# Kernel tuning notes

Hardware: AMD Instinct MI355X
Metric: run time of the kernel (lower is better)

## Reference

```python
"""Hybrid YOCO-style decoder trunk: MoBA block-sparse attention layer(s) first, then stick-breaking attention layer(s) that read one shared K/V.

Each layer runs three post-norm (DeepNorm) sub-layers, each modulated by an adaLN shift/scale/gate computed from c:
  half-step SwiGLU FFN -> token mixer -> half-step SwiGLU FFN   (macaron, residual weight 1/2 on the FFNs)
  x <- LayerNorm(alpha * x + w * (1 + gate) * f(x * (1 + scale) + shift))
Inputs : x (BATCH, SEQ, D_MODEL) float32, c (BATCH, D_MODEL) float32, plus weights.
Output : (BATCH, SEQ, D_MODEL).
"""
import jax, jax.numpy as jnp
from jax import lax

D_MODEL = 1024
BATCH = 32
SEQ = 2048
DEPTH = 2

N_HEADS = 8
HEAD_DIM = D_MODEL // N_HEADS
ROT_DIM = HEAD_DIM // 4
ROPE_THETA = 500000.0
D_FF = ((8 * D_MODEL // 3 + 255) // 256) * 256
MOBA_BLOCK = 256
MOBA_TOPK = 3
MOBA_Q_CHUNK = 64
SB_Q_BLOCK = 128
N_A_LAYERS = DEPTH // 2
N_B_LAYERS = DEPTH - N_A_LAYERS
DEEPNORM_ALPHA = (2.0 * DEPTH) ** 0.25
DEEPNORM_BETA = (8.0 * DEPTH) ** -0.25
LN_EPS = 1e-5
N_SUB = 3
NEG_INF = -1e30


def layer_norm(x, g, b):
    xf = x.astype(jnp.float32)
    mu = jnp.mean(xf, axis=-1, keepdims=True)
    var = jnp.mean(jnp.square(xf - mu), axis=-1, keepdims=True)
    return ((xf - mu) * lax.rsqrt(var + LN_EPS) * g.astype(jnp.float32) + b.astype(jnp.float32)).astype(x.dtype)


def modulate(x, shift, scale):
    return x * (1.0 + scale[:, None, :]) + shift[:, None, :]


def post_norm_residual(x, y, gate, weight, g, b):
    return layer_norm(DEEPNORM_ALPHA * x + weight * (1.0 + gate[:, None, :]) * y, g, b)


def swiglu(h, w_in, w_out):
    g, u = jnp.split(h @ w_in, 2, axis=-1)
    return (jax.nn.silu(g) * u) @ w_out


def split_heads(t):
    b, s, _ = t.shape
    return t.reshape(b, s, N_HEADS, HEAD_DIM).transpose(0, 2, 1, 3)


def merge_heads(t):
    b, h, s, d = t.shape
    return t.transpose(0, 2, 1, 3).reshape(b, s, h * d)


def partial_rotary(t, pos):
    half = ROT_DIM // 2
    inv_freq = jnp.power(ROPE_THETA, -jnp.arange(half, dtype=jnp.float32) * 2.0 / ROT_DIM)
    ang = pos.astype(jnp.float32)[:, None] * inv_freq[None, :]
    cos = jnp.cos(ang)[None, None]
    sin = jnp.sin(ang)[None, None]
    tr = t[..., :ROT_DIM].astype(jnp.float32)
    t1, t2 = tr[..., :half], tr[..., half:]
    rot = jnp.concatenate([t1 * cos - t2 * sin, t2 * cos + t1 * sin], axis=-1).astype(t.dtype)
    return jnp.concatenate([rot, t[..., ROT_DIM:]], axis=-1)


def _moba_one_sequence(q_b, kb_b, vb_b, idx_b, k_own_b, v_own_b, own_mask, scale):
    h, qc, n_sel = idx_b.shape
    heads = jnp.arange(h)[:, None, None]
    kg = kb_b[heads, idx_b]
    vg = vb_b[heads, idx_b]
    s_sel = jnp.einsum('hqd,hqjkd->hqjk', q_b, kg).reshape(h, qc, -1).astype(jnp.float32) * scale
    s_own = jnp.einsum('hqd,hkd->hqk', q_b, k_own_b).astype(jnp.float32) * scale
    s_own = jnp.where(own_mask[None], s_own, NEG_INF)
    p = jax.nn.softmax(jnp.concatenate([s_sel, s_own], axis=-1), axis=-1).astype(vg.dtype)
    n_k = n_sel * MOBA_BLOCK
    p_sel = p[..., :n_k].reshape(h, qc, n_sel, MOBA_BLOCK)
    p_own = p[..., n_k:]
    return (jnp.einsum('hqjk,hqjkd->hqd', p_sel, vg)
            + jnp.einsum('hqk,hkd->hqd', p_own, v_own_b))


def moba_attention(q, k, v):
    '''MoBA: each query gates fully-past 256-blocks by q . mean(k_block), keeps top-min(3, #past) blocks
    plus its own block (causal inside), and attends over the gathered keys/values. q,k,v (B,H,S,dh).'''
    b, h, s, dh = q.shape
    scale = dh ** -0.5
    n_full = s // MOBA_BLOCK
    kbar = k[:, :, :n_full * MOBA_BLOCK].reshape(b, h, n_full, MOBA_BLOCK, dh).astype(jnp.float32).mean(axis=3)
    outs = []
    for t0 in range(0, s, MOBA_Q_CHUNK):
        cur = t0 // MOBA_BLOCK
        own_lo = cur * MOBA_BLOCK
        own_hi = min(own_lo + MOBA_BLOCK, s)
        q_c = q[:, :, t0:t0 + MOBA_Q_CHUNK]
        k_own = k[:, :, own_lo:own_hi]
        v_own = v[:, :, own_lo:own_hi]
        own_mask = (own_lo + jnp.arange(own_hi - own_lo))[None, :] <= (t0 + jnp.arange(MOBA_Q_CHUNK))[:, None]
        n_sel = min(MOBA_TOPK, cur)
        if n_sel == 0:
            sc = jnp.einsum('bhqd,bhkd->bhqk', q_c, k_own).astype(jnp.float32) * scale
            p = jax.nn.softmax(jnp.where(own_mask[None, None], sc, NEG_INF), axis=-1).astype(v.dtype)
            outs.append(jnp.einsum('bhqk,bhkd->bhqd', p, v_own))
        else:
            gate = jnp.einsum('bhqd,bhnd->bhqn', q_c.astype(jnp.float32), kbar[:, :, :cur])
            _, idx = lax.top_k(gate, n_sel)
            kb = k[:, :, :cur * MOBA_BLOCK].reshape(b, h, cur, MOBA_BLOCK, dh)
            vb = v[:, :, :cur * MOBA_BLOCK].reshape(b, h, cur, MOBA_BLOCK, dh)
            o = lax.map(lambda a: _moba_one_sequence(a[0], a[1], a[2], a[3], a[4], a[5], own_mask, scale),
                        (q_c, kb, vb, idx, k_own, v_own))
            outs.append(o)
    return jnp.concatenate(outs, axis=2)


def stick_breaking_attention(q, k, v):
    '''Stick-breaking: beta = sigmoid(q.k/sqrt(d)), A[t,s] = beta[t,s] prod_{s<j<t}(1-beta[t,j]), s<t only.
    q (B,H,S,dh); k, v (B,H,S,dh) shared.'''
    b, h, s, dh = q.shape
    scale = dh ** -0.5
    outs = []
    for t0 in range(0, s, SB_Q_BLOCK):
        t1 = t0 + SB_Q_BLOCK
        z = jnp.einsum('bhqd,bhkd->bhqk', q[:, :, t0:t1], k[:, :, :t1]).astype(jnp.float32) * scale
        strict = jnp.arange(t1)[None, :] < (t0 + jnp.arange(SB_Q_BLOCK))[:, None]
        log_keep = jnp.where(strict, jax.nn.log_sigmoid(-z), 0.0)
        log_after = lax.cumsum(log_keep, axis=3, reverse=True) - log_keep
        w = jnp.where(strict, jnp.exp(jax.nn.log_sigmoid(z) + log_after), 0.0)
        outs.append(jnp.einsum('bhqk,bhkd->bhqd', w.astype(v.dtype), v[:, :, :t1]))
    return jnp.concatenate(outs, axis=2)


def setup_inputs(seed: int = 0) -> dict:
    key = jax.random.key(seed)
    ks = jax.random.split(key, 14)
    d, f = D_MODEL, D_FF
    nrm = jax.random.normal
    return {
        'x': nrm(ks[0], (BATCH, SEQ, d), jnp.float32),
        'c': nrm(ks[1], (BATCH, d), jnp.float32),
        'w_ada': nrm(ks[2], (DEPTH, d, 3 * N_SUB * d), jnp.float32) * (0.1 * d ** -0.5),
        'b_ada': nrm(ks[3], (DEPTH, 3 * N_SUB * d), jnp.float32) * 0.01,
        'ln_g': 1.0 + 0.02 * nrm(ks[4], (DEPTH, N_SUB, d), jnp.float32),
        'ln_b': 0.02 * nrm(ks[5], (DEPTH, N_SUB, d), jnp.float32),
        'w_ffn_in': nrm(ks[6], (DEPTH, 2, d, 2 * f), jnp.float32) * d ** -0.5,
        'w_ffn_out': nrm(ks[7], (DEPTH, 2, f, d), jnp.float32) * (f ** -0.5 * DEEPNORM_BETA),
        'w_qkv_a': nrm(ks[8], (N_A_LAYERS, d, 3 * d), jnp.float32) * d ** -0.5,
        'w_q_b': nrm(ks[9], (N_B_LAYERS, d, d), jnp.float32) * d ** -0.5,
        'w_kv_ada': nrm(ks[10], (d, 2 * d), jnp.float32) * (0.1 * d ** -0.5),
        'b_kv_ada': nrm(ks[11], (2 * d,), jnp.float32) * 0.01,
        'w_kv_b': nrm(ks[12], (d, 2 * d), jnp.float32) * d ** -0.5,
        'w_o': nrm(ks[13], (DEPTH, d, d), jnp.float32) * (d ** -0.5 * DEEPNORM_BETA),
    }


def reference(x, c, w_ada, b_ada, ln_g, ln_b, w_ffn_in, w_ffn_out, w_qkv_a, w_q_b,
              w_kv_ada, b_kv_ada, w_kv_b, w_o):
    b, s, d = x.shape
    pos = jnp.arange(s)
    cond = jax.nn.silu(c)
    k_sh = None
    v_sh = None
    for l in range(DEPTH):
        if l == N_A_LAYERS:
            kv_mod = (cond @ w_kv_ada + b_kv_ada).reshape(b, 2, d)
            kv = modulate(x, kv_mod[:, 0], kv_mod[:, 1]) @ w_kv_b
            k_sh, v_sh = jnp.split(kv, 2, axis=-1)
            k_sh = split_heads(k_sh)
            v_sh = split_heads(v_sh)
        mod = (cond @ w_ada[l] + b_ada[l]).reshape(b, 3 * N_SUB, d)
        h = modulate(x, mod[:, 0], mod[:, 1])
        x = post_norm_residual(x, swiglu(h, w_ffn_in[l, 0], w_ffn_out[l, 0]), mod[:, 2], 0.5, ln_g[l, 0], ln_b[l, 0])
        h = modulate(x, mod[:, 3], mod[:, 4])
        if l < N_A_LAYERS:
            q, k, v = jnp.split(h @ w_qkv_a[l], 3, axis=-1)
            q = partial_rotary(split_heads(q), pos)
            k = partial_rotary(split_heads(k), pos)
            y = moba_attention(q, k, split_heads(v))
        else:
            q = split_heads(h @ w_q_b[l - N_A_LAYERS])
            y = stick_breaking_attention(q, k_sh, v_sh)
        y = merge_heads(y) @ w_o[l]
        x = post_norm_residual(x, y, mod[:, 5], 1.0, ln_g[l, 1], ln_b[l, 1])
        h = modulate(x, mod[:, 6], mod[:, 7])
        x = post_norm_residual(x, swiglu(h, w_ffn_in[l, 1], w_ffn_out[l, 1]), mod[:, 8], 0.5, ln_g[l, 2], ln_b[l, 2])
    return x
```

## Files before the change

### kernel.hip

```cpp
#include <hip/hip_runtime.h>
#include <hip/hip_cooperative_groups.h>
#include <cstdio>
namespace cg = cooperative_groups;

#define LAS __attribute__((address_space(3)))
#define DI __device__ __forceinline__
typedef unsigned short bf16_t;
typedef short bf16x8 __attribute__((ext_vector_type(8)));
typedef short s16x4 __attribute__((ext_vector_type(4)));
typedef float f32x4 __attribute__((ext_vector_type(4)));
typedef float f32x2 __attribute__((ext_vector_type(2)));
typedef float f32x16 __attribute__((ext_vector_type(16)));
typedef unsigned u32x4 __attribute__((ext_vector_type(4)));
typedef unsigned u32x2 __attribute__((ext_vector_type(2)));
typedef __bf16 bf16x2_t __attribute__((ext_vector_type(2)));

constexpr int T_TOK = 65536, DM = 1024, DFF = 2816, SEQ = 2048, NB = 32, NH = 8;
constexpr float DN_ALPHA = 1.4142135623730951f;
constexpr float LN_EPS = 1e-5f;

constexpr size_t WS_WIN   = 0;
constexpr size_t WS_WOUT  = WS_WIN  + 4ull * 5632 * 1024 * 2;
constexpr size_t WS_WQKV  = WS_WOUT + 4ull * 1024 * 2816 * 2;
constexpr size_t WS_WQB   = WS_WQKV + 3072ull * 1024 * 2;
constexpr size_t WS_WKVB  = WS_WQB  + 1024ull * 1024 * 2;
constexpr size_t WS_WO    = WS_WKVB + 2048ull * 1024 * 2;
constexpr size_t WS_MOD   = WS_WO   + 2ull * 1024 * 1024 * 2;
constexpr size_t WS_KVMOD = WS_MOD  + 2ull * 32 * 9216 * 4;
constexpr size_t WS_ROT   = WS_KVMOD + 32ull * 2048 * 4;
constexpr size_t WS_KPART = WS_ROT  + 2ull * 2048 * 16 * 4;
constexpr size_t WS_HB    = WS_KPART + 256ull * 2 * 1024 * 4;
constexpr size_t WS_QB    = WS_HB   + (size_t)T_TOK * DM * 2;
constexpr size_t WS_KB    = WS_QB   + (size_t)T_TOK * DM * 2;
constexpr size_t WS_VT    = WS_KB   + (size_t)T_TOK * DM * 2;
constexpr size_t WS_ACT   = WS_VT   + (size_t)T_TOK * DM * 2;
constexpr size_t WS_END   = WS_ACT  + (size_t)T_TOK * DFF * 2;

struct Params {
    const float* x; const float* c; const float* w_ada; const float* b_ada; const float* ln_g; const float* ln_b;
    const float* w_ffn_in; const float* w_ffn_out; const float* w_qkv_a; const float* w_q_b; const float* w_kv_ada; const float* b_kv_ada;
    const float* w_kv_b; const float* w_o; float* out; unsigned char* ws;
};

DI int opaque_tid() { int t = threadIdx.x; asm volatile("" : "+v"(t)); return t; }
DI int opaque_bid() { int t = blockIdx.x; asm volatile("" : "+s"(t)); return t; }
DI unsigned pk2(float a, float b) { f32x2 v = {a, b}; bf16x2_t r = __builtin_convertvector(v, bf16x2_t); return __builtin_bit_cast(unsigned, r); }
DI float bf2f(short s) { return __uint_as_float(((unsigned)(unsigned short)s) << 16); }

namespace pg8 {
constexpr int BM = 256, BK = 64, HALF = 128, HTB = HALF * BK * 2, STAGE_BYTES = 8 * HTB, NXCD = 8, WGM = 8;
DI int lds_byte(int r, int c) { const int st = (r >> 4) * 2 + (c >> 5), rr = r & 15, cc = c & 31, ob = rr * 64 + cc * 2; return st * 1024 + (ob ^ (((ob >> 9) & 1) << 5)); }
DI void stage_rc(int b, int& R, int& C) { const int st = b / 1024, sb = b % 1024, swz = sb ^ (((sb >> 9) & 1) << 5); R = (st >> 1) * 16 + swz / 64; C = (st & 1) * 32 + (swz % 64) / 2; }
DI int perm32(int rho) { const int n = rho >> 4, i = rho & 15; return 8 * (i >> 2) + 4 * n + (i & 3); }

struct Unit { int pm, pn; };
struct Gemm { const bf16_t* A; const bf16_t* Bt; int M, N, K; };

struct StaticOrder {
    int nM, nN, nwg, G, c;
    DI void init(int M, int N, int G_, int c_) { nM = M / BM; nN = N / BM; nwg = nM * nN; G = G_; c = c_; }
    DI bool next(int i, Unit& u) const {
        const long L = (long)i * G + c; if (L >= nwg) return false;
        int wgid = (int)L; { const int q = nwg / NXCD, r = nwg % NXCD, xcd = wgid % NXCD, off = wgid / NXCD; wgid = (xcd < r ? xcd * (q + 1) : r * (q + 1) + (xcd - r) * q) + off; }
        const int nig = WGM * nN, gid = wgid / nig, fm = gid * WGM, gsz = (nM - fm) < WGM ? (nM - fm) : WGM;
        u.pm = fm + ((wgid % nig) % gsz); u.pn = (wgid % nig) / gsz; return true;
    }
};


struct EpiZ {
    static constexpr bool PERM = false;
    const float* res; float* out; const float* gate; float w;
    DI void operator()(const f32x4 (&acc)[2][2][4][2], const Unit& u, int wr, int wc, int fr, int fq) const {
        const int row0 = u.pm * BM + wr * 64 + fr, col0 = u.pn * BM + wc * 32 + 4 * fq;
        const float* gp = gate + (size_t)(u.pm >> 3) * 9216 + col0;
        f32x4 cf[2][2];
#pragma unroll
        for (int bj = 0; bj < 2; ++bj)
#pragma unroll
            for (int n = 0; n < 2; ++n) { const f32x4 g = *(const f32x4*)(gp + bj * HALF + n * 16); cf[bj][n] = (g + 1.0f) * w; }
#pragma unroll
        for (int ai = 0; ai < 2; ++ai)
#pragma unroll
            for (int m = 0; m < 4; ++m) { const size_t off = (size_t)(row0 + ai * HALF + m * 16) * DM + col0;
#pragma unroll
                for (int bj = 0; bj < 2; ++bj)
#pragma unroll
                    for (int n = 0; n < 2; ++n) { const f32x4 rs = *(const f32x4*)(res + off + bj * HALF + n * 16);
                        *(f32x4*)(out + off + bj * HALF + n * 16) = rs * DN_ALPHA + cf[bj][n] * acc[ai][bj][m][n]; }
                asm volatile("" ::: "memory"); }
    }
};
struct EpiSwiglu {
    static constexpr bool PERM = true;
    bf16_t* O;
    DI void operator()(const f32x4 (&acc)[2][2][4][2], const Unit& u, int wr, int wc, int fr, int fq) const {
        const int row0 = u.pm * BM + wr * 64 + fr, col0 = u.pn * HALF + wc * 32 + 8 * fq;
#pragma unroll
        for (int ai = 0; ai < 2; ++ai)
#pragma unroll
            for (int m = 0; m < 4; ++m) {
                float a[8];
#pragma unroll
                for (int n = 0; n < 2; ++n)
#pragma unroll
                    for (int j = 0; j < 4; ++j) { const float g = acc[ai][0][m][n][j], uu = acc[ai][1][m][n][j];
                        a[n * 4 + j] = g * __builtin_amdgcn_rcpf(1.0f + __expf(-g)) * uu; }
                u32x4 w; w.x = pk2(a[0], a[1]); w.y = pk2(a[2], a[3]); w.z = pk2(a[4], a[5]); w.w = pk2(a[6], a[7]);
                *(u32x4*)(O + (size_t)(row0 + ai * HALF + m * 16) * DFF + col0) = w; }
    }
};
struct EpiBf16 {
    static constexpr bool PERM = true;
    bf16_t* O; int ldc;
    DI void operator()(const f32x4 (&acc)[2][2][4][2], const Unit& u, int wr, int wc, int fr, int fq) const {
        const int row0 = u.pm * BM + wr * 64 + fr, col0 = u.pn * BM + wc * 32 + 8 * fq;
#pragma unroll
        for (int ai = 0; ai < 2; ++ai)
#pragma unroll
            for (int m = 0; m < 4; ++m) { bf16_t* rowp = O + (size_t)(row0 + ai * HALF + m * 16) * ldc + col0;
#pragma unroll
                for (int bj = 0; bj < 2; ++bj) { const f32x4 v0 = acc[ai][bj][m][0], v1 = acc[ai][bj][m][1];
                    u32x4 w; w.x = pk2(v0[0], v0[1]); w.y = pk2(v0[2], v0[3]); w.z = pk2(v1[0], v1[1]); w.w = pk2(v1[2], v1[3]);
                    *(u32x4*)(rowp + bj * HALF) = w; } }
    }
};
struct EpiQKRot {
    static constexpr bool PERM = true;
    bf16_t* Q; bf16_t* K; const float* rot; float* kpart;
    DI void operator()(const f32x4 (&acc)[2][2][4][2], const Unit& u, int wr, int wc, int fr, int fq) const {
        const int row0 = u.pm * BM + wr * 64 + fr; const int isk = (u.pn >= 4) ? 1 : 0; const int cc = (u.pn - 4 * isk) * BM;
        bf16_t* base = isk ? K : Q; const int col0 = cc + wc * 32 + 8 * fq;
        f32x4 cs[2][2];
#pragma unroll
        for (int bj = 0; bj < 2; ++bj)
#pragma unroll
            for (int n = 0; n < 2; ++n) cs[bj][n] = (f32x4){0.f, 0.f, 0.f, 0.f};
#pragma unroll
        for (int ai = 0; ai < 2; ++ai)
#pragma unroll
            for (int m = 0; m < 4; ++m) { const int row = row0 + ai * HALF + m * 16; const int pos = row & (SEQ - 1);
                f32x4 c0 = {1.f, 1.f, 1.f, 1.f}, c1 = c0, s0 = {0.f, 0.f, 0.f, 0.f}, s1 = s0;
                if (wc == 0) { const float* rp = rot + pos * 16 + 8 * (fq & 1); c0 = *(const f32x4*)rp; c1 = *(const f32x4*)(rp + 4); s0 = *(const f32x4*)(rp + 2048 * 16); s1 = *(const f32x4*)(rp + 2048 * 16 + 4);
                    if (fq < 2) { s0 = -s0; s1 = -s1; } }
#pragma unroll
                for (int bj = 0; bj < 2; ++bj) { f32x4 v0 = acc[ai][bj][m][0], v1 = acc[ai][bj][m][1];
                    if (wc == 0) { f32x4 p0, p1;
#pragma unroll
                        for (int j = 0; j < 4; ++j) { p0[j] = __shfl_xor(v0[j], 32); p1[j] = __shfl_xor(v1[j], 32); }
                        v0 = v0 * c0 + p0 * s0; v1 = v1 * c1 + p1 * s1; }
                    cs[bj][0] += v0; cs[bj][1] += v1;
                    u32x4 w; w.x = pk2(v0[0], v0[1]); w.y = pk2(v0[2], v0[3]); w.z = pk2(v1[0], v1[1]); w.w = pk2(v1[2], v1[3]);
                    *(u32x4*)(base + (size_t)row * DM + col0 + bj * HALF) = w; } }
        if (isk) {
#pragma unroll
            for (int bj = 0; bj < 2; ++bj)
#pragma unroll
                for (int n = 0; n < 2; ++n) { f32x4 v = cs[bj][n];
#pragma unroll
                    for (int j = 0; j < 4; ++j) { float t = v[j]; t += __shfl_xor(t, 1); t += __shfl_xor(t, 2); t += __shfl_xor(t, 4); t += __shfl_xor(t, 8); v[j] = t; }
                    if (fr == 0) *(f32x4*)(kpart + (size_t)(u.pm * 2 + wr) * DM + col0 + bj * HALF + 4 * n) = v; }
        }
    }
};

template <class Epi, class Sched>
DI void gemm_phase(LAS unsigned char* lds, const Gemm g, const Sched& S, const Epi& E) {
    const int tid = opaque_tid(), wid = __builtin_amdgcn_readfirstlane(tid >> 6), lane = tid & 63, wr = wid >> 2, wc = wid & 3, fr = lane & 15, fq = lane >> 4;
    const int K = g.K, nt = K / BK;
    unsigned voffA[2], voffB[2];
#pragma unroll
    for (int i = 0; i < 2; ++i) { int R, C; stage_rc(tid * 16 + i * 8192, R, C); const int Rb = Epi::PERM ? ((R & ~31) + perm32(R & 31)) : R;
        voffA[i] = (unsigned)(R * K + C) * 2u; voffB[i] = (unsigned)(Rb * K + C) * 2u; }
    const size_t kstep = (size_t)(BK * 2);
    const size_t hstep = (size_t)HALF * K * 2;
    const size_t tstep = 2 * hstep;
    const unsigned ldsw = (unsigned)wid * 1024u;
    const int aoff = lds_byte(wr * 64 + fr, fq * 8), boff = lds_byte(wc * 32 + fr, fq * 8);
#define PG8_SA(b, h) (((b) * 2 + (h)) * HTB)
#define PG8_SB(b, h) ((4 + (b) * 2 + (h)) * HTB)
#define PG8_STAGE(bufoff, gbase, voff) do { _Pragma("unroll") for (int _i = 0; _i < 2; ++_i) \
        __builtin_amdgcn_global_load_lds((const unsigned*)((const char*)(gbase) + (voff)[_i]), (LAS unsigned*)(lds + (bufoff) + ldsw + _i * 8192), 16, 0, 0); } while (0)
#define PG8_LDA(dst, b, h) do { _Pragma("unroll") for (int m = 0; m < 4; ++m) _Pragma("unroll") for (int k = 0; k < 2; ++k) dst[m][k] = *(const LAS bf16x8*)(lds + PG8_SA(b, h) + aoff + m * 2048 + k * 1024); } while (0)
#define PG8_LDB(dst, b, h) do { _Pragma("unroll") for (int n = 0; n < 2; ++n) _Pragma("unroll") for (int k = 0; k < 2; ++k) dst[n][k] = *(const LAS bf16x8*)(lds + PG8_SB(b, h) + boff + n * 2048 + k * 1024); } while (0)
#define PG8_MMA(ai, bj, At, Bt) do { __builtin_amdgcn_s_setprio(1); _Pragma("unroll") for (int m = 0; m < 4; ++m) _Pragma("unroll") for (int n = 0; n < 2; ++n) _Pragma("unroll") for (int k = 0; k < 2; ++k) \
        acc[ai][bj][m][n] = __builtin_amdgcn_mfma_f32_16x16x32_bf16(Bt[n][k], At[m][k], acc[ai][bj][m][n], 0, 0, 0); __builtin_amdgcn_s_setprio(0); } while (0)
#define PG8_WAIT_V(n) asm volatile("s_waitcnt vmcnt(" #n ")" ::: "memory")
#define PG8_WAIT_L(n) asm volatile("s_waitcnt lgkmcnt(" #n ")" ::: "memory")
#define PG8_BAR __builtin_amdgcn_s_barrier()
#define PG8_SCHED __builtin_amdgcn_sched_barrier(0)
    Unit cur, nxt; int ui = 0;
    if (!S.next(0, cur)) return;
    f32x4 acc[2][2][4][2];
#pragma unroll
    for (int a = 0; a < 2; ++a)
#pragma unroll
        for (int b = 0; b < 2; ++b)
#pragma unroll
            for (int m = 0; m < 4; ++m)
#pragma unroll
                for (int n = 0; n < 2; ++n) acc[a][b][m][n] = (f32x4){0.f, 0.f, 0.f, 0.f};
    bf16x8 At[4][2], B0[2][2], B1[2][2];
    const char* cA = (const char*)g.A + (size_t)cur.pm * tstep; const char* cB = (const char*)g.Bt + (size_t)cur.pn * tstep;
    PG8_STAGE(PG8_SB(0, 0), cB, voffB); PG8_STAGE(PG8_SA(0, 0), cA, voffA); PG8_STAGE(PG8_SB(0, 1), cB + hstep, voffB); PG8_STAGE(PG8_SA(0, 1), cA + hstep, voffA);
    if (wr == 1) PG8_BAR;
    PG8_WAIT_V(4); PG8_BAR;
    PG8_STAGE(PG8_SB(1, 0), cB + kstep, voffB); PG8_STAGE(PG8_SA(1, 0), cA + kstep, voffA); PG8_STAGE(PG8_SB(1, 1), cB + hstep + kstep, voffB);
    PG8_WAIT_V(6); PG8_BAR;
    for (;;) {
        const bool has_next = S.next(ui + 1, nxt);
        const char* nA = has_next ? (const char*)g.A + (size_t)nxt.pm * tstep : cA; const char* nB = has_next ? (const char*)g.Bt + (size_t)nxt.pn * tstep : cB;
        for (int t = 0; t < nt; t += 2) {
            const bool last = (t == nt - 2);
            const char* a1 = cA + (size_t)(t + 1) * kstep;
            const char* a2 = last ? nA : cA + (size_t)(t + 2) * kstep; const char* b2 = last ? nB : cB + (size_t)(t + 2) * kstep;
            const char* a3 = a2 + kstep; const char* b3 = b2 + kstep;
            PG8_LDB(B0, 0, 0); PG8_SCHED; PG8_LDA(At, 0, 0); PG8_STAGE(PG8_SA(1, 1), a1 + hstep, voffA);
            PG8_WAIT_L(8); PG8_BAR; PG8_WAIT_L(0); PG8_MMA(0, 0, At, B0); PG8_BAR; PG8_SCHED;
            PG8_LDB(B1, 0, 1); PG8_STAGE(PG8_SB(0, 0), b2, voffB);
            PG8_BAR; PG8_WAIT_L(0); PG8_MMA(0, 1, At, B1); PG8_BAR;
            PG8_LDA(At, 0, 1); PG8_STAGE(PG8_SA(0, 0), a2, voffA);
            PG8_BAR; PG8_WAIT_L(0); PG8_MMA(1, 0, At, B0); PG8_BAR; PG8_SCHED;
            PG8_STAGE(PG8_SB(0, 1), b2 + hstep, voffB);
            PG8_WAIT_V(6); PG8_BAR; PG8_MMA(1, 1, At, B1); PG8_BAR;
            PG8_LDB(B0, 1, 0); PG8_SCHED; PG8_LDA(At, 1, 0); PG8_STAGE(PG8_SA(0, 1), a2 + hstep, voffA);
            PG8_WAIT_L(8); PG8_BAR; PG8_WAIT_L(0); PG8_MMA(0, 0, At, B0); PG8_BAR; PG8_SCHED;
            PG8_LDB(B1, 1, 1); PG8_STAGE(PG8_SB(1, 0), b3, voffB);
            PG8_BAR; PG8_WAIT_L(0); PG8_MMA(0, 1, At, B1); PG8_BAR;
            PG8_LDA(At, 1, 1); PG8_STAGE(PG8_SA(1, 0), a3, voffA);
            PG8_BAR; PG8_WAIT_L(0); PG8_MMA(1, 0, At, B0); PG8_BAR; PG8_SCHED;
            PG8_STAGE(PG8_SB(1, 1), b3 + hstep, voffB);
            PG8_WAIT_V(6); PG8_BAR; PG8_MMA(1, 1, At, B1); PG8_BAR;
        }
        E(acc, cur, wr, wc, fr, fq);
        if (!has_next) break;
#pragma unroll
        for (int a = 0; a < 2; ++a)
#pragma unroll
            for (int b = 0; b < 2; ++b)
#pragma unroll
                for (int m = 0; m < 4; ++m)
#pragma unroll
                    for (int n = 0; n < 2; ++n) acc[a][b][m][n] = (f32x4){0.f, 0.f, 0.f, 0.f};
        cur = nxt; cA = nA; cB = nB; ++ui;
    }
    PG8_WAIT_V(0);
    if (wr == 0) PG8_BAR;
    PG8_BAR;
#undef PG8_SA
#undef PG8_SB
#undef PG8_STAGE
#undef PG8_LDA
#undef PG8_LDB
#undef PG8_MMA
#undef PG8_WAIT_V
#undef PG8_WAIT_L
#undef PG8_BAR
#undef PG8_SCHED
}
}

DI int crow(int reg, int h) { return (reg & 3) + 8 * (reg >> 2) + 4 * h; }

DI void transpose_tile(LAS float* tile, const float* __restrict__ src, bf16_t* __restrict__ dst, int K, int N, int mode, int tk, int tn) {
    const int t = opaque_tid(), k0 = tk * 64, n0 = tn * 64;
    { const int r = t >> 4, c4 = (t & 15) * 4;
#pragma unroll
      for (int rr = 0; rr < 2; ++rr) { const f32x4 v = *(const f32x4*)(src + (size_t)(k0 + r + 32 * rr) * N + n0 + c4);
          LAS float* tp = tile + (r + 32 * rr) * 65 + c4; tp[0] = v[0]; tp[1] = v[1]; tp[2] = v[2]; tp[3] = v[3]; } }
    __syncthreads();
    { const int n = t >> 3, k8 = (t & 7) * 8; float a[8];
#pragma unroll
      for (int i = 0; i < 8; ++i) a[i] = tile[(k8 + i) * 65 + n];
      int nn = n0 + n, drow = nn;
      if (mode == 1) { const int up = nn >= DFF ? 1 : 0; const int c = nn - up * DFF; drow = (c >> 7) * 256 + up * 128 + (c & 127); }
      u32x4 w; w.x = pk2(a[0], a[1]); w.y = pk2(a[2], a[3]); w.z = pk2(a[4], a[5]); w.w = pk2(a[6], a[7]);
      *(u32x4*)(dst + (size_t)drow * K + k0 + k8) = w; }
    __syncthreads();
}

DI void sincos_d(float ang, float& cs, float& sn) {
    const double x = (double)ang; const double n = __builtin_rint(x * 0.63661977236758134308); const double y = x - n * 1.57079632679489661923; const double y2 = y * y;
    double s = -1.0 / 39916800.0; s = s * y2 + 1.0 / 362880.0; s = s * y2 - 1.0 / 5040.0; s = s * y2 + 1.0 / 120.0; s = s * y2 - 1.0 / 6.0; s = s * y2 + 1.0; s = s * y;
    double c = 1.0 / 479001600.0; c = c * y2 - 1.0 / 3628800.0; c = c * y2 + 1.0 / 40320.0; c = c * y2 - 1.0 / 720.0; c = c * y2 + 1.0 / 24.0; c = c * y2 - 0.5; c = c * y2 + 1.0;
    const int q = ((int)n) & 3;
    const double cc = (q == 0) ? c : (q == 1) ? -s : (q == 2) ? -c : s;
    const double ss = (q == 0) ? s : (q == 1) ? c : (q == 2) ? -s : -c;
    cs = (float)cc; sn = (float)ss;
}

DI void prep_phase(const Params& p, LAS unsigned char* lds) {
    const int t = opaque_tid(), wave = t >> 6, lane = t & 63, r = lane & 31, hh = lane >> 5; const int bid = opaque_bid();
    float* MOD = (float*)(p.ws + WS_MOD); float* KVMOD = (float*)(p.ws + WS_KVMOD); float* ROT = (float*)(p.ws + WS_ROT);
    const int gw = bid * 8 + wave;
    for (int mt = gw; mt < 640; mt += gridDim.x * 8) {
        const int gc0 = mt * 32; const float* W; int ldw; const float* bias; float* dst; int dstride;
        if (gc0 < 18432) { const int l = gc0 >= 9216 ? 1 : 0; const int j0 = gc0 - l * 9216; W = p.w_ada + (size_t)l * 1024 * 9216 + j0; ldw = 9216; bias = p.b_ada + l * 9216 + j0; dst = MOD + (size_t)l * 32 * 9216 + j0; dstride = 9216; }
        else { const int j0 = gc0 - 18432; W = p.w_kv_ada + j0; ldw = 2048; bias = p.b_kv_ada + j0; dst = KVMOD + j0; dstride = 2048; }
        f32x16 acc;
#pragma unroll
        for (int i = 0; i < 16; ++i) acc[i] = 0.f;
        const float* cp = p.c + r * 1024 + hh; const float* wp = W + (size_t)hh * ldw + r;
#pragma unroll 8
        for (int it = 0; it < 512; ++it) { const float cv = cp[2 * it]; const float a = cv / (1.0f + __expf(-cv)); const float bv = wp[(size_t)(2 * it) * ldw];
            acc = __builtin_amdgcn_mfma_f32_32x32x2f32(a, bv, acc, 0, 0, 0); }
        const float bb = bias[r];
#pragma unroll
        for (int reg = 0; reg < 16; ++reg) dst[(size_t)crow(reg, hh) * dstride + r] = acc[reg] + bb;
    }
    { const int gt = (gridDim.x - 1 - bid) * 512 + t;
      if (gt < 2048 * 16) { const int pos = gt >> 4, i = gt & 15; const float invf = __builtin_amdgcn_exp2f(-(float)i * (18.931568569324174f / 16.0f));
          const float ang = (float)pos * invf; float cs, sn; sincos_d(ang, cs, sn); ROT[gt] = cs; ROT[2048 * 16 + gt] = sn; } }
    LAS float* tile = (LAS float*)lds;
    for (int it = bid; it < 10496; it += gridDim.x) {
        const float* src; bf16_t* dst; int K, N, mode = 0, loc;
        if (it < 5632) { const int j = it / 1408; loc = it - j * 1408; src = p.w_ffn_in + (size_t)j * 1024 * 5632; dst = (bf16_t*)(p.ws + WS_WIN) + (size_t)j * 5632 * 1024; K = 1024; N = 5632; mode = 1; }
        else if (it < 8448) { const int j = (it - 5632) / 704; loc = it - 5632 - j * 704; src = p.w_ffn_out + (size_t)j * 2816 * 1024; dst = (bf16_t*)(p.ws + WS_WOUT) + (size_t)j * 1024 * 2816; K = 2816; N = 1024; }
        else if (it < 9216) { loc = it - 8448; src = p.w_qkv_a; dst = (bf16_t*)(p.ws + WS_WQKV); K = 1024; N = 3072; }
        else if (it < 9472) { loc = it - 9216; src = p.w_q_b; dst = (bf16_t*)(p.ws + WS_WQB); K = 1024; N = 1024; }
        else if (it < 9984) { loc = it - 9472; src = p.w_kv_b; dst = (bf16_t*)(p.ws + WS_WKVB); K = 1024; N = 2048; }
        else { const int j = (it - 9984) / 256; loc = it - 9984 - j * 256; src = p.w_o + (size_t)j * 1024 * 1024; dst = (bf16_t*)(p.ws + WS_WO) + (size_t)j * 1024 * 1024; K = 1024; N = 1024; }
        const int ntn = N / 64; const int tk = loc / ntn, tn = loc - tk * ntn;
        transpose_tile(tile, src, dst, K, N, mode, tk, tn);
    }
}

DI void row_phase(const float* zin, float* xout, const float* lng, const float* lnb, bf16_t* h1, const float* m1, int st1, bf16_t* h2, const float* m2, int st2) {
    const int tid = opaque_tid(); const int wave = tid >> 6, lane = tid & 63;
    const int gw = opaque_bid() * 8 + wave, nw = gridDim.x * 8;
    for (int row = gw; row < T_TOK; row += nw) {
        const int b = row >> 11; f32x4 v[4];
#pragma unroll
        for (int i = 0; i < 4; ++i) v[i] = *(const f32x4*)(zin + (size_t)row * DM + i * 256 + lane * 4);
        if (lng) {
            float s = 0.f;
#pragma unroll
            for (int i = 0; i < 4; ++i) s += (v[i][0] + v[i][1]) + (v[i][2] + v[i][3]);
#pragma unroll
            for (int o = 32; o >= 1; o >>= 1) s += __shfl_xor(s, o);
            const float mean = s * (1.0f / 1024.0f); float q = 0.f;
#pragma unroll
            for (int i = 0; i < 4; ++i) { const f32x4 d = v[i] - mean; q += (d[0] * d[0] + d[1] * d[1]) + (d[2] * d[2] + d[3] * d[3]); }
#pragma unroll
            for (int o = 32; o >= 1; o >>= 1) q += __shfl_xor(q, o);
            const float rstd = 1.0f / sqrtf(q * (1.0f / 1024.0f) + LN_EPS);
#pragma unroll
            for (int i = 0; i < 4; ++i) { const f32x4 g = *(const f32x4*)(lng + i * 256 + lane * 4), bb = *(const f32x4*)(lnb + i * 256 + lane * 4);
                v[i] = (v[i] - mean) * rstd * g + bb; *(f32x4*)(xout + (size_t)row * DM + i * 256 + lane * 4) = v[i]; }
        }
        if (h1) {
            const float* sh = m1 + (size_t)b * st1;
#pragma unroll
            for (int i = 0; i < 4; ++i) { const f32x4 a = *(const f32x4*)(sh + i * 256 + lane * 4), sc = *(const f32x4*)(sh + 1024 + i * 256 + lane * 4);
                const f32x4 h = v[i] * (sc + 1.0f) + a; u32x2 w; w.x = pk2(h[0], h[1]); w.y = pk2(h[2], h[3]); *(u32x2*)(h1 + (size_t)row * DM + i * 256 + lane * 4) = w; }
        }
        if (h2) {
            const float* sh = m2 + (size_t)b * st2;
#pragma unroll
            for (int i = 0; i < 4; ++i) { const f32x4 a = *(const f32x4*)(sh + i * 256 + lane * 4), sc = *(const f32x4*)(sh + 1024 + i * 256 + lane * 4);
                const f32x4 h = v[i] * (sc + 1.0f) + a; u32x2 w; w.x = pk2(h[0], h[1]); w.y = pk2(h[2], h[3]); *(u32x2*)(h2 + (size_t)row * DM + i * 256 + lane * 4) = w; }
        }
    }
}

DI f32x16 mfma32(bf16x8 a, bf16x8 b, f32x16 c) { return __builtin_amdgcn_mfma_f32_32x32x16_bf16(a, b, c, 0, 0, 0); }
DI bf16x8 pack8(const f32x16& x, int s) {
    u32x4 p; p.x = pk2(x[8 * s], x[8 * s + 1]); p.y = pk2(x[8 * s + 2], x[8 * s + 3]); p.z = pk2(x[8 * s + 4], x[8 * s + 5]); p.w = pk2(x[8 * s + 6], x[8 * s + 7]);
    return __builtin_bit_cast(bf16x8, p);
}
DI bf16x8 ldg16(const char* base, unsigned voff) { return *(const bf16x8*)(base + voff); }
DI s16x4 ldg8(const char* base, unsigned voff) { return *(const s16x4*)(base + voff); }
DI void pv_step(f32x16 (&O)[4], const f32x16& pt, const char* vb, unsigned vvoff) {
#pragma unroll
    for (int s = 0; s < 2; ++s) { const bf16x8 pf = pack8(pt, s);
#pragma unroll
        for (int dt = 0; dt < 4; ++dt) { const char* vp = vb + (size_t)(32 * dt) * T_TOK * 2 + 32 * s;
            const s16x4 lo = ldg8(vp, vvoff), hi = ldg8(vp + 16, vvoff);
            const bf16x8 vf = __builtin_shufflevector(lo, hi, 0, 1, 2, 3, 4, 5, 6, 7);
            O[dt] = mfma32(vf, pf, O[dt]); } }
}
DI void store_ot(const f32x16 (&O)[4], float inv, bf16_t* orow, int hh) {
#pragma unroll
    for (int dt = 0; dt < 4; ++dt)
#pragma unroll
        for (int rq = 0; rq < 4; ++rq) { u32x2 w; w.x = pk2(O[dt][4 * rq] * inv, O[dt][4 * rq + 1] * inv); w.y = pk2(O[dt][4 * rq + 2] * inv, O[dt][4 * rq + 3] * inv);
            *(u32x2*)(orow + 32 * dt + 8 * rq + 4 * hh) = w; }
}

DI void moba_phase(const bf16_t* __restrict__ Q, const bf16_t* __restrict__ Kb, const bf16_t* __restrict__ VT, const float* __restrict__ kpart, bf16_t* __restrict__ out) {
    const int tid = opaque_tid(); const int wave = __builtin_amdgcn_readfirstlane(tid >> 6), lane = tid & 63, r = lane & 31, hh = lane >> 5;
    const float c2 = 0.08838834764831845f * 1.4426950408889634f;
    const unsigned kvoff = (unsigned)(r * DM + 8 * hh) * 2u, vvoff = (unsigned)(r * T_TOK + 4 * hh) * 2u;
    for (int bh = opaque_bid(); bh < NB * NH; bh += gridDim.x) {
        const int b = bh >> 3, head = bh & 7;
        const bf16_t* Kh = Kb + (size_t)b * SEQ * DM + head * 128;
        const bf16_t* Vh = VT + (size_t)(head * 128) * T_TOK + (size_t)b * SEQ;
        for (int cur = 0; cur < 8; ++cur) {
            const int g = (wave + cur) & 7; const int qpos = 256 * cur + 32 * g + r;
            const char* qb = (const char*)(Q + ((size_t)b * SEQ + 256 * cur + 32 * g) * DM + head * 128);
            bf16x8 qf[8];
#pragma unroll
            for (int ks = 0; ks < 8; ++ks) qf[ks] = ldg16(qb + 32 * ks, kvoff);
            unsigned selmask = (1u << cur) - 1u;
            if (cur > 3) {
                float v1 = -3.0e38f, v2 = -3.0e38f, v3 = -3.0e38f; int i1 = 0, i2 = 0, i3 = 0;
#pragma unroll 1
                for (int kb = 0; kb < cur; ++kb) {
                    const float* kp = kpart + (size_t)((b * 8 + kb) * 2) * DM + head * 128 + 8 * hh; float acc = 0.f;
#pragma unroll
                    for (int ks = 0; ks < 8; ++ks) { const f32x4 a0 = *(const f32x4*)(kp + 16 * ks), a1 = *(const f32x4*)(kp + 16 * ks + 4), b0 = *(const f32x4*)(kp + DM + 16 * ks), b1 = *(const f32x4*)(kp + DM + 16 * ks + 4);
                        const f32x4 k0 = a0 + b0, k1 = a1 + b1;
#pragma unroll
                        for (int j = 0; j < 4; ++j) { acc += bf2f(qf[ks][j]) * k0[j]; acc += bf2f(qf[ks][4 + j]) * k1[j]; }
                        if (ks & 1) asm volatile("" ::: "memory"); }
                    acc += __shfl_xor(acc, 32);
                    const bool g1 = acc > v1, g2 = acc > v2, g3 = acc > v3;
                    v3 = g2 ? v2 : (g3 ? acc : v3); i3 = g2 ? i2 : (g3 ? kb : i3);
                    v2 = g1 ? v1 : (g2 ? acc : v2); i2 = g1 ? i1 : (g2 ? kb : i2);
                    v1 = g1 ? acc : v1; i1 = g1 ? kb : i1;
                }
                selmask = (1u << i1) | (1u << i2) | (1u << i3);
            }
            float m = -1.0e30f, lsum = 0.f; f32x16 O[4];
#pragma unroll
            for (int dt = 0; dt < 4; ++dt)
#pragma unroll
                for (int i = 0; i < 16; ++i) O[dt][i] = 0.f;
            for (int kb = 0; kb <= cur; ++kb) {
                const bool own = (kb == cur); const bool lsel = own || (((selmask >> kb) & 1u) != 0u);
                if (!own && __ballot(lsel) == 0ull) continue;
                const int ntile = own ? (((32 * g + 31) >> 6) + 1) : 4;
                for (int tile = 0; tile < ntile; ++tile) {
                    const int kbase = 256 * kb + 64 * tile;
                    const char* kp0 = (const char*)(Kh + (size_t)kbase * DM); const char* kp1 = kp0 + 32 * DM * 2;
                    f32x16 s0, s1;
#pragma unroll
                    for (int i = 0; i < 16; ++i) { s0[i] = 0.f; s1[i] = 0.f; }
#pragma unroll
                    for (int ks = 0; ks < 8; ++ks) s0 = mfma32(ldg16(kp0 + 32 * ks, kvoff), qf[ks], s0);
                    asm volatile("" ::: "memory");
#pragma unroll
                    for (int ks = 0; ks < 8; ++ks) s1 = mfma32(ldg16(kp1 + 32 * ks, kvoff), qf[ks], s1);
                    asm volatile("" ::: "memory");
                    float mt = -3.0e30f;
#pragma unroll
                    for (int reg = 0; reg < 16; ++reg) { const int key0 = kbase + crow(reg, hh);
                        const bool v0 = lsel && (key0 <= qpos), v1 = lsel && (key0 + 32 <= qpos);
                        s0[reg] = v0 ? s0[reg] * c2 : -3.0e30f; s1[reg] = v1 ? s1[reg] * c2 : -3.0e30f; mt = fmaxf(mt, fmaxf(s0[reg], s1[reg])); }
                    mt = fmaxf(mt, __shfl_xor(mt, 32));
                    const float mn = fmaxf(m, mt); const float alpha = __builtin_amdgcn_exp2f(m - mn); m = mn;
                    float ps = 0.f;
#pragma unroll
                    for (int reg = 0; reg < 16; ++reg) { s0[reg] = __builtin_amdgcn_exp2f(s0[reg] - mn); s1[reg] = __builtin_amdgcn_exp2f(s1[reg] - mn); ps += s0[reg] + s1[reg]; }
                    lsum = lsum * alpha + ps;
                    if (__ballot(alpha != 1.0f) != 0ull) {
#pragma unroll
                        for (int dt = 0; dt < 4; ++dt) O[dt] = O[dt] * alpha; }
                    const char* vb = (const char*)(Vh + kbase);
                    pv_step(O, s0, vb, vvoff);
                    asm volatile("" ::: "memory");
                    pv_step(O, s1, vb + 64, vvoff);
                    asm volatile("" ::: "memory");
                }
            }
            lsum += __shfl_xor(lsum, 32);
            store_ot(O, 1.0f / lsum, out + ((size_t)b * SEQ + qpos) * DM + head * 128, hh);
        }
    }
}

DI void sb_phase(const bf16_t* __restrict__ Q, const bf16_t* __restrict__ Kb, const bf16_t* __restrict__ VT, bf16_t* __restrict__ out) {
    const int tid = opaque_tid(); const int wave = __builtin_amdgcn_readfirstlane(tid >> 6), lane = tid & 63, r = lane & 31, hh = lane >> 5;
    const float scale = 0.08838834764831845f;
    const unsigned kvoff = (unsigned)(r * DM + 8 * hh) * 2u, vvoff = (unsigned)(r * T_TOK + 4 * hh) * 2u;
    for (int bh = opaque_bid(); bh < NB * NH; bh += gridDim.x) {
        const int b = bh >> 3, head = bh & 7;
        const bf16_t* Kh = Kb + (size_t)b * SEQ * DM + head * 128;
        const bf16_t* Vh = VT + (size_t)(head * 128) * T_TOK + (size_t)b * SEQ;
        for (int i8 = 0; i8 < 8; ++i8) {
            const int t0 = 32 * (wave + 8 * i8); const int qpos = t0 + r;
            const char* qb = (const char*)(Q + ((size_t)b * SEQ + t0) * DM + head * 128);
            bf16x8 qf[8];
#pragma unroll
            for (int ks = 0; ks < 8; ++ks) qf[ks] = ldg16(qb + 32 * ks, kvoff);
            float R = 0.f; f32x16 O[4];
#pragma unroll
            for (int dt = 0; dt < 4; ++dt)
#pragma unroll
                for (int i = 0; i < 16; ++i) O[dt][i] = 0.f;
            for (int kbase = t0; kbase >= 0; kbase -= 32) {
                f32x16 s;
#pragma unroll
                for (int i = 0; i < 16; ++i) s[i] = 0.f;
                const char* kp0 = (const char*)(Kh + (size_t)kbase * DM);
#pragma unroll
                for (int ks = 0; ks < 8; ++ks) s = mfma32(ldg16(kp0 + 32 * ks, kvoff), qf[ks], s);
                float L[16];
#pragma unroll
                for (int reg = 0; reg < 16; ++reg) { const int key = kbase + crow(reg, hh); const bool valid = key < qpos; const float z = s[reg] * scale;
                    const float sp = fmaxf(z, 0.f) + __logf(1.0f + __expf(-fabsf(z)));
                    L[reg] = valid ? sp : 0.f; s[reg] = valid ? z : -1.0e30f; }
                float Gt[4], Go[4];
#pragma unroll
                for (int g4 = 0; g4 < 4; ++g4) { L[4 * g4 + 2] += L[4 * g4 + 3]; L[4 * g4 + 1] += L[4 * g4 + 2]; L[4 * g4] += L[4 * g4 + 1]; Gt[g4] = L[4 * g4]; }
#pragma unroll
                for (int g4 = 0; g4 < 4; ++g4) Go[g4] = __shfl_xor(Gt[g4], 32);
                float run = R;
#pragma unroll
                for (int g4 = 3; g4 >= 0; --g4) { const float after = run + (hh == 0 ? Go[g4] : 0.f);
#pragma unroll
                    for (int i = 0; i < 4; ++i) s[4 * g4 + i] = __expf(s[4 * g4 + i] - (after + L[4 * g4 + i]));
                    run += Gt[g4] + Go[g4]; }
                R = run;
                pv_step(O, s, (const char*)(Vh + kbase), vvoff);
                if (__ballot(R <= 104.0f) == 0ull) break;
            }
            store_ot(O, 1.0f, out + ((size_t)b * SEQ + qpos) * DM + head * 128, hh);
        }
    }
}

enum { PH_PREP = 0, PH_ROW, PH_SWIGLU, PH_Z, PH_QKROT, PH_BF16, PH_MOBA, PH_SB };
constexpr int NPH = 25;

__global__ void __launch_bounds__(512) fwd_megakernel(Params p) {
    extern __shared__ __attribute__((aligned(16))) unsigned char smem[];
    LAS unsigned char* lds = (LAS unsigned char*)smem;
    cg::grid_group grid = cg::this_grid();
    unsigned char* ws = p.ws;
    bf16_t* HB = (bf16_t*)(ws + WS_HB); bf16_t* QB = (bf16_t*)(ws + WS_QB); bf16_t* KB = (bf16_t*)(ws + WS_KB); bf16_t* VT = (bf16_t*)(ws + WS_VT); bf16_t* ACT = (bf16_t*)(ws + WS_ACT);
    const bf16_t* WIN = (const bf16_t*)(ws + WS_WIN); const bf16_t* WOUT = (const bf16_t*)(ws + WS_WOUT); const bf16_t* WQKV = (const bf16_t*)(ws + WS_WQKV);
    const bf16_t* WQB = (const bf16_t*)(ws + WS_WQB); const bf16_t* WKVB = (const bf16_t*)(ws + WS_WKVB); const bf16_t* WO = (const bf16_t*)(ws + WS_WO);
    const float* MOD = (const float*)(ws + WS_MOD); const float* KVMOD = (const float*)(ws + WS_KVMOD); const float* ROT = (const float*)(ws + WS_ROT); float* KPART = (float*)(ws + WS_KPART);
    float* X = p.out;

    for (int ph = 0; ph < NPH; ++ph) {
        int type = PH_PREP, sync = 1;
        const bf16_t* gA = nullptr; const bf16_t* gB = nullptr; int gM = T_TOK, gN = 0, gK = DM; bf16_t* gO = nullptr; int gld = DM;
        const float* zres = X; const float* zgate = nullptr; float zw = 0.5f;
        const float* rin = X; float* rout = X; const float* rg = nullptr; const float* rb = nullptr; bf16_t* rh1 = nullptr; const float* rm1 = nullptr; int rs1 = 9216; bf16_t* rh2 = nullptr; const float* rm2 = nullptr; int rs2 = 2048;
        const int l = ph >= 13 ? 1 : 0;
        const float* modl = MOD + (size_t)l * 32 * 9216;
        switch (ph) {
            case 0: type = PH_PREP; break;
            case 1: type = PH_ROW; rin = p.x; rh1 = HB; rm1 = MOD; break;
            case 2: case 10: case 15: case 22: { type = PH_SWIGLU; const int s = (ph == 2 || ph == 15) ? 0 : 1; gA = HB; gB = WIN + (size_t)(l * 2 + s) * 5632 * 1024; gN = 5632; gK = DM; gO = ACT; } break;
            case 3: case 11: case 16: case 23: { type = PH_Z; const int s = (ph == 3 || ph == 16) ? 0 : 1; gA = ACT; gB = WOUT + (size_t)(l * 2 + s) * 1024 * 2816; gN = DM; gK = DFF; zres = (ph == 3) ? p.x : X; zgate = modl + (s ? 8 : 2) * 1024; zw = 0.5f; } break;
            case 4: case 17: type = PH_ROW; rg = p.ln_g + (l * 3 + 0) * 1024; rb = p.ln_b + (l * 3 + 0) * 1024; rh1 = HB; rm1 = modl + 3 * 1024; break;
            case 5: type = PH_QKROT; gA = HB; gB = WQKV; gN = 2048; sync = 0; break;
            case 6: type = PH_BF16; gA = WQKV + (size_t)2048 * 1024; gB = HB; gM = DM; gN = T_TOK; gO = VT; gld = T_TOK; break;
            case 7: type = PH_MOBA; break;
            case 8: case 20: type = PH_Z; gA = HB; gB = WO + (size_t)l * 1024 * 1024; gN = DM; gK = DM; zgate = modl + 5 * 1024; zw = 1.0f; break;
            case 9: case 21: type = PH_ROW; rg = p.ln_g + (l * 3 + 1) * 1024; rb = p.ln_b + (l * 3 + 1) * 1024; rh1 = HB; rm1 = modl + 6 * 1024; break;
            case 12: type = PH_ROW; rg = p.ln_g + 2 * 1024; rb = p.ln_b + 2 * 1024; rh1 = HB; rm1 = MOD + (size_t)32 * 9216; rh2 = QB; rm2 = KVMOD; break;
            case 13: type = PH_BF16; gA = QB; gB = WKVB; gN = DM; gO = KB; gld = DM; sync = 0; break;
            case 14: type = PH_BF16; gA = WKVB + (size_t)1024 * 1024; gB = QB; gM = DM; gN = T_TOK; gO = VT; gld = T_TOK; sync = 0; break;
            case 18: type = PH_BF16; gA = HB; gB = WQB; gN = DM; gO = QB; gld = DM; break;
            case 19: type = PH_SB; break;
            case 24: type = PH_ROW; rg = p.ln_g + 5 * 1024; rb = p.ln_b + 5 * 1024; break;
            default: break;
        }
        pg8::Gemm gm; gm.A = gA; gm.Bt = gB; gm.M = gM; gm.N = gN; gm.K = gK;
        pg8::StaticOrder so; so.init(gM, gN > 0 ? gN : 256, gridDim.x, opaque_bid());
        if (type == PH_PREP) prep_phase(p, lds);
        else if (type == PH_ROW) row_phase(rin, rout, rg, rb, rh1, rm1, rs1, rh2, rm2, rs2);
        else if (type == PH_SWIGLU) { pg8::EpiSwiglu e; e.O = gO; pg8::gemm_phase(lds, gm, so, e); }
        else if (type == PH_Z) { pg8::EpiZ e; e.res = zres; e.out = X; e.gate = zgate; e.w = zw; pg8::gemm_phase(lds, gm, so, e); }
        else if (type == PH_QKROT) { pg8::EpiQKRot e; e.Q = QB; e.K = KB; e.rot = ROT; e.kpart = KPART; pg8::gemm_phase(lds, gm, so, e); }
        else if (type == PH_BF16) { pg8::EpiBf16 e; e.O = gO; e.ldc = gld; pg8::gemm_phase(lds, gm, so, e); }
        else if (type == PH_MOBA) moba_phase(QB, KB, VT, KPART, HB);
        else if (type == PH_SB) sb_phase(QB, KB, VT, HB);
        if (sync) grid.sync();
    }
}

constexpr int LDS_BYTES = pg8::STAGE_BYTES;

extern "C" void kernel_launch(void* const* d_in, const int* in_sizes, int n_in, void* d_out, int out_size, void* d_ws, size_t ws_size, hipStream_t stream) {
    static int grid_blocks = 0;
    if (grid_blocks == 0) {
        if (n_in != 14 || out_size != T_TOK * DM || ws_size < WS_END) { fprintf(stderr, "kernel_launch: unexpected shapes (n_in %d out %d ws %zu need %zu)\n", n_in, out_size, ws_size, (size_t)WS_END); grid_blocks = -1; return; }
        int dev = 0, cus = 0, per_cu = 0;
        hipGetDevice(&dev);
        hipDeviceGetAttribute(&cus, hipDeviceAttributeMultiprocessorCount, dev);
        if (hipFuncSetAttribute((const void*)fwd_megakernel, hipFuncAttributeMaxDynamicSharedMemorySize, LDS_BYTES) != hipSuccess) { fprintf(stderr, "kernel_launch: hipFuncSetAttribute failed\n"); grid_blocks = -1; return; }
        hipOccupancyMaxActiveBlocksPerMultiprocessor(&per_cu, (const void*)fwd_megakernel, 512, LDS_BYTES);
        if (per_cu < 1) { fprintf(stderr, "kernel_launch: occupancy query says %d blocks/CU\n", per_cu); per_cu = 1; }
        (void)hipGetLastError();
        grid_blocks = cus;
    }
    if (grid_blocks < 0) return;
    Params p{};
    p.x = (const float*)d_in[0]; p.c = (const float*)d_in[1]; p.w_ada = (const float*)d_in[2]; p.b_ada = (const float*)d_in[3]; p.ln_g = (const float*)d_in[4]; p.ln_b = (const float*)d_in[5];
    p.w_ffn_in = (const float*)d_in[6]; p.w_ffn_out = (const float*)d_in[7]; p.w_qkv_a = (const float*)d_in[8]; p.w_q_b = (const float*)d_in[9]; p.w_kv_ada = (const float*)d_in[10]; p.b_kv_ada = (const float*)d_in[11];
    p.w_kv_b = (const float*)d_in[12]; p.w_o = (const float*)d_in[13]; p.out = (float*)d_out; p.ws = (unsigned char*)d_ws;
    void* args[] = {&p};
    hipError_t e = hipLaunchCooperativeKernel((const void*)fwd_megakernel, dim3(grid_blocks), dim3(512), args, LDS_BYTES, stream);
    if (e != hipSuccess) fprintf(stderr, "cooperative launch failed: %s (grid %d)\n", hipGetErrorString(e), grid_blocks);
}
```

Measured before the change: 9.537 ms.

## Stage MoBA K/V tiles through double-buffered LDS shared by all waves

The MoBA attention phase now loads each 64-key K and V tile cooperatively into padded, double-buffered LDS, prefetching the next tile into registers while computing the current one. Before, each wave re-read K and V straight from global memory. All eight waves in the block share the staged tiles, so global/L2 traffic drops. In exchange, every tile of the causal prefix is loaded and followed by a block-wide barrier, even tiles no wave selected, so barrier and load overhead grow. A probe macro that repeats a chosen phase is also added but is disabled by default.

```diff
diff --git a/kernel.hip b/kernel.hip
--- a/kernel.hip
+++ b/kernel.hip
@@ -387,14 +387,19 @@
             *(u32x2*)(orow + 32 * dt + 8 * rq + 4 * hh) = w; }
 }
 
-DI void moba_phase(const bf16_t* __restrict__ Q, const bf16_t* __restrict__ Kb, const bf16_t* __restrict__ VT, const float* __restrict__ kpart, bf16_t* __restrict__ out) {
+constexpr int MK_PITCH = 272, MV_PITCH = 136, MK_BYTES = 64 * MK_PITCH, MV_BYTES = 128 * MV_PITCH;
+DI void moba_phase(const bf16_t* __restrict__ Q, const bf16_t* __restrict__ Kb, const bf16_t* __restrict__ VT, const float* __restrict__ kpart, bf16_t* __restrict__ out, LAS unsigned char* lds) {
     const int tid = opaque_tid(); const int wave = __builtin_amdgcn_readfirstlane(tid >> 6), lane = tid & 63, r = lane & 31, hh = lane >> 5;
     const float c2 = 0.08838834764831845f * 1.4426950408889634f;
-    const unsigned kvoff = (unsigned)(r * DM + 8 * hh) * 2u, vvoff = (unsigned)(r * T_TOK + 4 * hh) * 2u;
+    const unsigned kvoff = (unsigned)(r * DM + 8 * hh) * 2u;
+    const unsigned kst_off = (unsigned)((tid >> 3) * DM * 2 + (tid & 7) * 16), kst_lds = (unsigned)((tid >> 3) * MK_PITCH + (tid & 7) * 16);
+    const unsigned vst_off = (unsigned)((tid >> 2) * T_TOK * 2 + (tid & 3) * 16), vst_lds = (unsigned)((tid >> 2) * MV_PITCH + (tid & 3) * 16);
+    const unsigned kfr = (unsigned)(r * MK_PITCH + 16 * hh), vfr = (unsigned)(r * MV_PITCH + 8 * hh);
+    LAS unsigned char* ldsK = lds; LAS unsigned char* ldsV = lds + 2 * MK_BYTES;
     for (int bh = opaque_bid(); bh < NB * NH; bh += gridDim.x) {
         const int b = bh >> 3, head = bh & 7;
-        const bf16_t* Kh = Kb + (size_t)b * SEQ * DM + head * 128;
-        const bf16_t* Vh = VT + (size_t)(head * 128) * T_TOK + (size_t)b * SEQ;
+        const char* Kh = (const char*)(Kb + (size_t)b * SEQ * DM + head * 128);
+        const char* Vh = (const char*)(VT + (size_t)(head * 128) * T_TOK + (size_t)b * SEQ);
         for (int cur = 0; cur < 8; ++cur) {
             const int g = (wave + cur) & 7; const int qpos = 256 * cur + 32 * g + r;
             const char* qb = (const char*)(Q + ((size_t)b * SEQ + 256 * cur + 32 * g) * DM + head * 128);
@@ -426,22 +431,29 @@
             for (int dt = 0; dt < 4; ++dt)
 #pragma unroll
                 for (int i = 0; i < 16; ++i) O[dt][i] = 0.f;
-            for (int kb = 0; kb <= cur; ++kb) {
-                const bool own = (kb == cur); const bool lsel = own || (((selmask >> kb) & 1u) != 0u);
-                if (!own && __ballot(lsel) == 0ull) continue;
-                const int ntile = own ? (((32 * g + 31) >> 6) + 1) : 4;
-                for (int tile = 0; tile < ntile; ++tile) {
-                    const int kbase = 256 * kb + 64 * tile;
-                    const char* kp0 = (const char*)(Kh + (size_t)kbase * DM); const char* kp1 = kp0 + 32 * DM * 2;
+            const int ntiles = 4 * (cur + 1);
+            {
+                const bf16x8 k0 = ldg16(Kh, kst_off), k1 = ldg16(Kh + 128, kst_off), v0 = ldg16(Vh, vst_off), v1 = ldg16(Vh + 64, vst_off);
+                *(LAS bf16x8*)(ldsK + kst_lds) = k0; *(LAS bf16x8*)(ldsK + kst_lds + 128) = k1;
+                const u32x4 w0 = __builtin_bit_cast(u32x4, v0), w1 = __builtin_bit_cast(u32x4, v1);
+                *(LAS u32x2*)(ldsV + vst_lds) = (u32x2){w0.x, w0.y}; *(LAS u32x2*)(ldsV + vst_lds + 8) = (u32x2){w0.z, w0.w};
+                *(LAS u32x2*)(ldsV + vst_lds + 64) = (u32x2){w1.x, w1.y}; *(LAS u32x2*)(ldsV + vst_lds + 72) = (u32x2){w1.z, w1.w};
+            }
+            __syncthreads();
+            for (int t = 0; t < ntiles; ++t) {
+                const int buf = t & 1; const bool pf = (t + 1 < ntiles);
+                bf16x8 pk0, pk1, pv0, pv1;
+                if (pf) { const char* kn = Kh + (size_t)(64 * (t + 1)) * DM * 2; const char* vn = Vh + (size_t)(64 * (t + 1)) * 2;
+                    pk0 = ldg16(kn, kst_off); pk1 = ldg16(kn + 128, kst_off); pv0 = ldg16(vn, vst_off); pv1 = ldg16(vn + 64, vst_off); }
+                const int kb = t >> 2, kbase = 64 * t; const bool own = (kb == cur); const bool lsel = own || (((selmask >> kb) & 1u) != 0u);
+                const bool need = own ? (kbase <= 256 * cur + 32 * g + 31) : (__ballot(lsel) != 0ull);
+                if (need) {
+                    const LAS unsigned char* kt = ldsK + buf * MK_BYTES + kfr; const LAS unsigned char* vt = ldsV + buf * MV_BYTES + vfr;
                     f32x16 s0, s1;
 #pragma unroll
                     for (int i = 0; i < 16; ++i) { s0[i] = 0.f; s1[i] = 0.f; }
 #pragma unroll
-                    for (int ks = 0; ks < 8; ++ks) s0 = mfma32(ldg16(kp0 + 32 * ks, kvoff), qf[ks], s0);
-                    asm volatile("" ::: "memory");
-#pragma unroll
-                    for (int ks = 0; ks < 8; ++ks) s1 = mfma32(ldg16(kp1 + 32 * ks, kvoff), qf[ks], s1);
-                    asm volatile("" ::: "memory");
+                    for (int ks = 0; ks < 8; ++ks) { s0 = mfma32(*(const LAS bf16x8*)(kt + 32 * ks), qf[ks], s0); s1 = mfma32(*(const LAS bf16x8*)(kt + 32 * MK_PITCH + 32 * ks), qf[ks], s1); }
                     float mt = -3.0e30f;
 #pragma unroll
                     for (int reg = 0; reg < 16; ++reg) { const int key0 = kbase + crow(reg, hh);
@@ -456,12 +468,21 @@
                     if (__ballot(alpha != 1.0f) != 0ull) {
 #pragma unroll
                         for (int dt = 0; dt < 4; ++dt) O[dt] = O[dt] * alpha; }
-                    const char* vb = (const char*)(Vh + kbase);
-                    pv_step(O, s0, vb, vvoff);
-                    asm volatile("" ::: "memory");
-                    pv_step(O, s1, vb + 64, vvoff);
-                    asm volatile("" ::: "memory");
+#pragma unroll
+                    for (int sub = 0; sub < 2; ++sub)
+#pragma unroll
+                        for (int s = 0; s < 2; ++s) { const bf16x8 pf8 = pack8(sub ? s1 : s0, s);
+#pragma unroll
+                            for (int dt = 0; dt < 4; ++dt) { const LAS unsigned char* vp = vt + dt * 32 * MV_PITCH + sub * 64 + 32 * s;
+                                const s16x4 lo = *(const LAS s16x4*)vp, hi = *(const LAS s16x4*)(vp + 16);
+                                O[dt] = mfma32(__builtin_shufflevector(lo, hi, 0, 1, 2, 3, 4, 5, 6, 7), pf8, O[dt]); } }
                 }
+                if (pf) { LAS unsigned char* kd = ldsK + (buf ^ 1) * MK_BYTES + kst_lds; LAS unsigned char* vd = ldsV + (buf ^ 1) * MV_BYTES + vst_lds;
+                    *(LAS bf16x8*)kd = pk0; *(LAS bf16x8*)(kd + 128) = pk1;
+                    const u32x4 w0 = __builtin_bit_cast(u32x4, pv0), w1 = __builtin_bit_cast(u32x4, pv1);
+                    *(LAS u32x2*)vd = (u32x2){w0.x, w0.y}; *(LAS u32x2*)(vd + 8) = (u32x2){w0.z, w0.w};
+                    *(LAS u32x2*)(vd + 64) = (u32x2){w1.x, w1.y}; *(LAS u32x2*)(vd + 72) = (u32x2){w1.z, w1.w}; }
+                __syncthreads();
             }
             lsum += __shfl_xor(lsum, 32);
             store_ot(O, 1.0f / lsum, out + ((size_t)b * SEQ + qpos) * DM + head * 128, hh);
@@ -522,6 +543,12 @@
 
 enum { PH_PREP = 0, PH_ROW, PH_SWIGLU, PH_Z, PH_QKROT, PH_BF16, PH_MOBA, PH_SB };
 constexpr int NPH = 25;
+#ifndef PROBE_DUP
+#define PROBE_DUP -1
+#endif
+#ifndef PROBE_DUP2
+#define PROBE_DUP2 -1
+#endif
 
 __global__ void __launch_bounds__(512) fwd_megakernel(Params p) {
     extern __shared__ __attribute__((aligned(16))) unsigned char smem[];
@@ -560,6 +587,8 @@
             case 24: type = PH_ROW; rg = p.ln_g + 5 * 1024; rb = p.ln_b + 5 * 1024; break;
             default: break;
         }
+        const int reps = (ph == PROBE_DUP || ph == PROBE_DUP2) ? 2 : 1;
+        for (int rep = 0; rep < reps; ++rep) {
         pg8::Gemm gm; gm.A = gA; gm.Bt = gB; gm.M = gM; gm.N = gN; gm.K = gK;
         pg8::StaticOrder so; so.init(gM, gN > 0 ? gN : 256, gridDim.x, opaque_bid());
         if (type == PH_PREP) prep_phase(p, lds);
@@ -568,9 +597,10 @@
         else if (type == PH_Z) { pg8::EpiZ e; e.res = zres; e.out = X; e.gate = zgate; e.w = zw; pg8::gemm_phase(lds, gm, so, e); }
         else if (type == PH_QKROT) { pg8::EpiQKRot e; e.Q = QB; e.K = KB; e.rot = ROT; e.kpart = KPART; pg8::gemm_phase(lds, gm, so, e); }
         else if (type == PH_BF16) { pg8::EpiBf16 e; e.O = gO; e.ldc = gld; pg8::gemm_phase(lds, gm, so, e); }
-        else if (type == PH_MOBA) moba_phase(QB, KB, VT, KPART, HB);
+        else if (type == PH_MOBA) moba_phase(QB, KB, VT, KPART, HB, lds);
         else if (type == PH_SB) sb_phase(QB, KB, VT, HB);
-        if (sync) grid.sync();
+        if (sync || rep + 1 < reps) grid.sync();
+        }
     }
 }
 
```

Result: faster. 8.506 ms (-10.8%).
